# Kernel tuning notes

Measured on AMD Instinct MI355X. Metric: run time of the kernel, lower is better.

Reference implementation:

```python
import jax, jax.numpy as jnp
from jax import lax

D_MODEL = 1024
BATCH = 8
SEQ = 4096
DEPTH = 4

GRID_W = 64
CTX_LEN = 256
HEAD_DIM = 64
A_HEADS = 6
A_W = A_HEADS * HEAD_DIM
W_LORA = 64
A_LORA = 64
G_LORA = 128
A_COLS = 3 * A_W + W_LORA + A_LORA + G_LORA
B_GROUPS = 4
B_W = B_GROUPS * HEAD_DIM
CHUNK = 128
B_COLS = 2 * B_W
C_HEADS = 6
C_KV_HEADS = 2
C_GROUP = C_HEADS // C_KV_HEADS
C_W = C_HEADS * HEAD_DIM
C_KV_W = C_KV_HEADS * HEAD_DIM
C_COLS = C_W + 2 * C_KV_W
Q_BLOCK = 128
ROPE_THETA = 10000.0
ROPE_PAIRS = HEAD_DIM // 4
MIX_W = A_W + B_W + C_W
IN_COLS = A_COLS + B_COLS + C_COLS
D_FF = -(-8 * D_MODEL // (3 * 256)) * 256
NORM_EPS = 1e-6
GN_EPS = 64e-5


def rmsnorm(x, g):
    xf = x.astype(jnp.float32)
    y = xf * lax.rsqrt(jnp.mean(xf * xf, axis=-1, keepdims=True) + NORM_EPS)
    return (y * g.astype(jnp.float32)).astype(x.dtype)


def modulate(h, shift, scale):
    return h * (1 + scale) + shift


def swiglu(h, w1, w2):
    gate, up = jnp.split(h @ w1, 2, axis=-1)
    return (jax.nn.silu(gate) * up) @ w2


def short_conv3(z, w):
    zp = jnp.pad(z, ((0, 0), (1, 1), (0, 0)))
    return zp[:, :-2] * w[0] + zp[:, 1:-1] * w[1] + zp[:, 2:] * w[2]


def rope1d(x, ang):
    half = x.shape[-1] // 2
    cos = jnp.cos(ang).astype(x.dtype)
    sin = jnp.sin(ang).astype(x.dtype)
    x1, x2 = x[..., :half], x[..., half:]
    return jnp.concatenate([x1 * cos - x2 * sin, x2 * cos + x1 * sin], axis=-1)


def rope2d(x, ang_row, ang_col):
    half = HEAD_DIM // 2
    return jnp.concatenate([rope1d(x[..., :half], ang_row[None, :, None, :]),
                            rope1d(x[..., half:], ang_col[None, :, None, :])], axis=-1)


def heads(t):
    return t.reshape(t.shape[:-1] + (t.shape[-1] // HEAD_DIM, HEAD_DIM))


def rwkv_prepare(zA, conv, w0, w_up, a0, a_up, g_up, k_k, k_a):
    zA = short_conv3(zA, conv)
    r, k, v, wd, ad, gd = jnp.split(
        zA, [A_W, 2 * A_W, 3 * A_W, 3 * A_W + W_LORA, 3 * A_W + W_LORA + A_LORA], axis=-1)
    w_pre = (w0[:, None, None, :] + jnp.einsum('btr,drc->dbtc', jnp.tanh(wd), w_up)).astype(jnp.float32)
    decay = jnp.exp(-jnp.exp(-jax.nn.softplus(-w_pre) - 0.5))
    a = jax.nn.sigmoid(a0[:, None, None, :] + jnp.einsum('btr,drc->dbtc', ad, a_up))
    g = jax.nn.sigmoid(gd) @ g_up
    kk = heads(k * k_k).astype(jnp.float32)
    kk = kk / jnp.maximum(jnp.sqrt(jnp.sum(kk * kk, axis=-1, keepdims=True)), 1e-12)
    k_dir = k[None] * (1 + (a - 1) * k_a)
    return heads(r), heads(decay), heads(k_dir), heads(v), kk, heads(a), g


def _two_dirs(fwd, bwd):
    return jnp.moveaxis(jnp.stack([fwd, jnp.flip(bwd, axis=1)]).astype(jnp.float32), 2, 0)


def rwkv_scan(r, decay, k_dir, v, kk, a, state0):
    def step(S, inp):
        r_t, w_t, k_t, v_t, kk_t, a_t = inp
        sa = jnp.einsum('dbhij,dbhj->dbhi', S, -kk_t)
        S = S * w_t[..., None, :] + sa[..., :, None] * (kk_t * a_t)[..., None, :] + v_t[..., :, None] * k_t[..., None, :]
        return S, jnp.einsum('dbhij,dbhj->dbhi', S, r_t)
    xs = (_two_dirs(r, r), _two_dirs(decay[0], decay[1]), _two_dirs(k_dir[0], k_dir[1]),
          _two_dirs(v, v), _two_dirs(kk, kk), _two_dirs(a[0], a[1]))
    S, y = lax.scan(step, state0, xs)
    y = jnp.moveaxis(y, 0, 2)
    return y[0] + jnp.flip(y[1], axis=1), S


def rwkv_output(y_sum, r, k_dir, v, g, r_k, ln_g, ln_b, dtype):
    mu = jnp.mean(y_sum, axis=-1, keepdims=True)
    var = jnp.mean(jnp.square(y_sum - mu), axis=-1, keepdims=True)
    yn = ((y_sum - mu) * lax.rsqrt(var + GN_EPS)).reshape(y_sum.shape[:2] + (A_W,))
    yn = yn * ln_g.astype(jnp.float32) + ln_b.astype(jnp.float32)
    bonus = jnp.sum((r[None] * k_dir * r_k).astype(jnp.float32), axis=(0, -1))[..., None] * v.astype(jnp.float32)
    out = (yn + bonus.reshape(yn.shape)) * g.astype(jnp.float32)
    return out.astype(dtype)


def spatial_gate(zB, norm_g, sg_w, sg_b):
    zB = jax.nn.gelu(zB)
    u, v = jnp.split(zB, 2, axis=-1)
    n_b, t = v.shape[:2]
    v = rmsnorm(v.reshape(n_b, t, B_GROUPS, HEAD_DIM), norm_g.reshape(B_GROUPS, HEAD_DIM))
    v = v.reshape(n_b, t // CHUNK, CHUNK, B_GROUPS, HEAD_DIM)
    mixed = jnp.einsum('gpq,bnqgc->bnpgc', sg_w, v) + sg_b.T[:, :, None]
    return u * mixed.reshape(n_b, t, B_W)


def _split_qkv(zC):
    q, k, v = jnp.split(zC, [C_W, C_W + C_KV_W], axis=-1)
    return heads(q), heads(k), heads(v)


def _attend(q, keys, vals):
    s = jnp.einsum('bqhgd,bkhd->bhgqk', q, keys).astype(jnp.float32) * (HEAD_DIM ** -0.5)
    p = jax.nn.softmax(s, axis=-1).astype(vals.dtype)
    return jnp.einsum('bhgqk,bkhd->bqhgd', p, vals)


def gqa_attention(zC, zCc, q_g, k_g, ang_row, ang_col, need_ctx_out):
    q, k, v = _split_qkv(zC)
    qc, kc, vc = _split_qkv(zCc)
    q = rope2d(rmsnorm(q, q_g), ang_row, ang_col)
    k = rope2d(rmsnorm(k, k_g), ang_row, ang_col)
    kc = rmsnorm(kc, k_g)
    k_all = jnp.concatenate([k, kc], axis=1)
    v_all = jnp.concatenate([v, vc], axis=1)
    n_b, t = q.shape[:2]
    qb = q.reshape(n_b, t // Q_BLOCK, Q_BLOCK, C_KV_HEADS, C_GROUP, HEAD_DIM).swapaxes(0, 1)
    o = lax.map(lambda qblk: _attend(qblk, k_all, v_all), qb)
    o = o.swapaxes(0, 1).reshape(n_b, t, C_W)
    oc = None
    if need_ctx_out:
        qc = rmsnorm(qc, q_g).reshape(qc.shape[:2] + (C_KV_HEADS, C_GROUP, HEAD_DIM))
        oc = _attend(qc, kc, vc).reshape(qc.shape[:2] + (C_W,))
    return o, oc


def hybrid_layer(x, xc, c_act, cc_act, ang_row, ang_col, need_ctx_out,
                 n1, n2, ada_w, ada_b, w_in, conv, w0, w_up, a0, a_up, g_up, k_k, k_a, r_k,
                 ln_g, ln_b, sg_norm, sg_w, sg_b, q_g, k_g, w_out, w1, w2):
    sh1, sc1, g1, sh2, sc2, g2 = jnp.split((c_act @ ada_w + ada_b)[:, None, :], 6, axis=-1)
    shc1, scc1, gc1, shc2, scc2, gc2 = jnp.split(cc_act @ ada_w + ada_b, 6, axis=-1)
    z = modulate(rmsnorm(x, n1), sh1, sc1) @ w_in
    zc = modulate(rmsnorm(xc, n1), shc1, scc1) @ w_in
    zA, zB, zC = jnp.split(z, [A_COLS, A_COLS + B_COLS], axis=-1)
    zAc, zBc, zCc = jnp.split(zc, [A_COLS, A_COLS + B_COLS], axis=-1)

    pa = (conv, w0, w_up, a0, a_up, g_up, k_k, k_a)
    rc, dc, kdc, vcc, kkc, ac, gcA = rwkv_prepare(zAc, *pa)
    state0 = jnp.zeros((2, x.shape[0], A_HEADS, HEAD_DIM, HEAD_DIM), jnp.float32)
    yc, state_ctx = rwkv_scan(rc, dc, kdc, vcc, kkc, ac, state0)
    r, d, kd, v, kk, a, gA = rwkv_prepare(zA, *pa)
    y, _ = rwkv_scan(r, d, kd, v, kk, a, state_ctx)
    oA = rwkv_output(y, r, kd, v, gA, r_k, ln_g, ln_b, x.dtype)
    oB = spatial_gate(zB, sg_norm, sg_w, sg_b)
    oC, oCc = gqa_attention(zC, zCc, q_g, k_g, ang_row, ang_col, need_ctx_out)

    x = x + g1 * (jnp.concatenate([oA, oB, oC], axis=-1) @ w_out)
    x = x + g2 * swiglu(modulate(rmsnorm(x, n2), sh2, sc2), w1, w2)
    if need_ctx_out:
        oAc = rwkv_output(yc, rc, kdc, vcc, gcA, r_k, ln_g, ln_b, xc.dtype)
        oBc = spatial_gate(zBc, sg_norm, sg_w, sg_b)
        xc = xc + gc1 * (jnp.concatenate([oAc, oBc, oCc], axis=-1) @ w_out)
        xc = xc + gc2 * swiglu(modulate(rmsnorm(xc, n2), shc2, scc2), w1, w2)
    return x, xc


def setup_inputs(seed: int = 0) -> dict:
    key = jax.random.key(seed)
    ks = jax.random.split(key, 32)
    f32 = jnp.float32

    def nrm(k, shape, scale):
        return jax.random.normal(k, shape, f32) * scale

    conv_base = jnp.array([0.25, 0.8, 0.25], f32)[None, :, None]
    return {
        "x": nrm(ks[0], (BATCH, SEQ, D_MODEL), 1.0),
        "c": nrm(ks[1], (BATCH, D_MODEL), 1.0),
        "ctx": nrm(ks[2], (BATCH, CTX_LEN, D_MODEL), 1.0),
        "c_ctx": nrm(ks[3], (D_MODEL,), 1.0),
        "norm1_g": 1.0 + nrm(ks[4], (DEPTH, D_MODEL), 0.05),
        "norm2_g": 1.0 + nrm(ks[5], (DEPTH, D_MODEL), 0.05),
        "ada_w": nrm(ks[6], (DEPTH, D_MODEL, 6 * D_MODEL), 0.5 * D_MODEL ** -0.5),
        "ada_b": nrm(ks[7], (DEPTH, 6 * D_MODEL), 0.02),
        "w_in": nrm(ks[8], (DEPTH, D_MODEL, IN_COLS), D_MODEL ** -0.5),
        "rwkv_conv": conv_base + nrm(ks[9], (DEPTH, 3, A_COLS), 0.05),
        "rwkv_w0": jax.random.uniform(ks[10], (DEPTH, 2, A_W), f32, -5.0, 0.5),
        "rwkv_w_up": nrm(ks[11], (DEPTH, 2, W_LORA, A_W), 0.5 * W_LORA ** -0.5),
        "rwkv_a0": nrm(ks[12], (DEPTH, 2, A_W), 0.5),
        "rwkv_a_up": nrm(ks[13], (DEPTH, 2, A_LORA, A_W), 0.5 * A_LORA ** -0.5),
        "rwkv_g_up": nrm(ks[14], (DEPTH, G_LORA, A_W), G_LORA ** -0.5),
        "rwkv_k_k": 0.85 + nrm(ks[15], (DEPTH, A_W), 0.05),
        "rwkv_k_a": 1.0 + nrm(ks[16], (DEPTH, A_W), 0.05),
        "rwkv_r_k": nrm(ks[17], (DEPTH, A_HEADS, HEAD_DIM), 0.1),
        "rwkv_ln_g": 1.0 + nrm(ks[18], (DEPTH, A_W), 0.05),
        "rwkv_ln_b": nrm(ks[19], (DEPTH, A_W), 0.02),
        "sg_norm_g": 1.0 + nrm(ks[20], (DEPTH, B_W), 0.05),
        "sg_w": nrm(ks[21], (DEPTH, B_GROUPS, CHUNK, CHUNK), CHUNK ** -0.5),
        "sg_b": 1.0 + nrm(ks[22], (DEPTH, B_GROUPS, CHUNK), 0.05),
        "q_norm_g": 1.0 + nrm(ks[23], (DEPTH, HEAD_DIM), 0.05),
        "k_norm_g": 1.0 + nrm(ks[24], (DEPTH, HEAD_DIM), 0.05),
        "w_out": nrm(ks[25], (DEPTH, MIX_W, D_MODEL), MIX_W ** -0.5),
        "ffn_w1": nrm(ks[26], (DEPTH, D_MODEL, 2 * D_FF), D_MODEL ** -0.5),
        "ffn_w2": nrm(ks[27], (DEPTH, D_FF, D_MODEL), D_FF ** -0.5),
        "final_norm_g": 1.0 + nrm(ks[28], (D_MODEL,), 0.05),
    }


def reference(x, c, ctx, c_ctx, norm1_g, norm2_g, ada_w, ada_b, w_in, rwkv_conv, rwkv_w0, rwkv_w_up,
              rwkv_a0, rwkv_a_up, rwkv_g_up, rwkv_k_k, rwkv_k_a, rwkv_r_k, rwkv_ln_g, rwkv_ln_b,
              sg_norm_g, sg_w, sg_b, q_norm_g, k_norm_g, w_out, ffn_w1, ffn_w2, final_norm_g):
    n_tok = x.shape[1]
    ROWS = n_tok // GRID_W
    row = jnp.repeat(jnp.arange(ROWS, dtype=jnp.float32), GRID_W)
    col = jnp.tile(jnp.arange(GRID_W, dtype=jnp.float32), ROWS)
    inv_freq = ROPE_THETA ** (-jnp.arange(ROPE_PAIRS, dtype=jnp.float32) / ROPE_PAIRS)
    ang_row = row[:, None] * inv_freq[None, :]
    ang_col = col[:, None] * inv_freq[None, :]
    c_act = jax.nn.silu(c)
    cc_act = jax.nn.silu(c_ctx)
# ... rest of the reference not shown
```

## Files before the change

kernel.hip:

```cpp
#include <hip/hip_runtime.h>
#include <hip/hip_bf16.h>
#include <hip/hip_cooperative_groups.h>
#include <cstdio>
namespace cg = cooperative_groups;

typedef __attribute__((ext_vector_type(8))) short bf16x8;
typedef __attribute__((ext_vector_type(4))) float f32x4;
typedef unsigned short u16;
typedef __attribute__((ext_vector_type(2))) float float2v;

#define DEV __device__ __forceinline__
DEV int tid_l() { int t = threadIdx.x; asm volatile("" : "+v"(t)); return t; }
DEV int bid_l() { int b = blockIdx.x; asm volatile("" : "+s"(b)); return b; }

constexpr int DM = 1024, NBATCH = 8, SEQ = 4096, DEPTH = 4, CTXL = 256;
constexpr int MC = NBATCH * CTXL;
constexpr int ML = NBATCH * SEQ;
constexpr int MT = MC + ML;
constexpr int INC = 2560, DFF = 2816;
constexpr int NMT = MT / 128;
#ifndef PROBE_MASK
#define PROBE_MASK 0
#endif
#define SCAN_REP 1
#define ATT_REP 1
#define SG_REP 1

struct P {
  const float *x, *c, *ctx, *c_ctx, *n1g, *n2g, *ada_w, *ada_b, *w_in, *conv, *w0, *w_up, *a0, *a_up, *g_up,
      *k_k, *k_a, *r_k, *ln_g, *ln_b, *sgn, *sg_w, *sg_b, *q_g, *k_g, *w_out, *w1, *w2, *fng;
  float* out;
  u16 *wIn, *wOut, *w1t, *w2t, *wUpT, *aUpT, *gUpT, *sgW;
  float *mods, *rope;
  int* cnt;
  float* xc;
  u16 *act, *z, *h, *vTl, *vTc;
  float *y, *bonus, *invn;
};

DEV u16 f2bf(float f) {
  unsigned u = __float_as_uint(f);
  u += 0x7fffu + ((u >> 16) & 1u);
  return (u16)(u >> 16);
}
DEV float bf2f(u16 h) { return __uint_as_float(((unsigned)h) << 16); }
DEV unsigned pk2(float a, float b) { return (unsigned)f2bf(a) | ((unsigned)f2bf(b) << 16); }
DEV float sigmoidf_(float x) { return __builtin_amdgcn_rcpf(1.f + __expf(-x)); }
DEV float siluf_(float x) { return x * __builtin_amdgcn_rcpf(1.f + __expf(-x)); }
DEV float geluf_(float x) {
  float u = 0.7978845608028654f * (x + 0.044715f * x * x * x);
  return 0.5f * x * (1.f + tanhf(u));
}
DEV int swz(int r, int ch) { return r * 128 + ((ch ^ ((r >> 1) & 7)) << 4); }

template <int CTRL>
DEV float dppf(float v) {
  return __int_as_float(__builtin_amdgcn_update_dpp(0, __float_as_int(v), CTRL, 0xF, 0xF, false));
}
DEV float red16_sum(float v) {
  v += dppf<0xB1>(v);
  v += dppf<0x4E>(v);
  v += dppf<0x141>(v);
  v += dppf<0x140>(v);
  return v;
}
DEV float red16_max(float v) {
  v = fmaxf(v, dppf<0xB1>(v));
  v = fmaxf(v, dppf<0x4E>(v));
  v = fmaxf(v, dppf<0x141>(v));
  v = fmaxf(v, dppf<0x140>(v));
  return v;
}
DEV float wave_sum(float v) {
#pragma unroll
  for (int o = 32; o >= 1; o >>= 1) v += __shfl_xor(v, o);
  return v;
}
DEV f32x4 mfma16(bf16x8 a, bf16x8 b, f32x4 c) { return __builtin_amdgcn_mfma_f32_16x16x32_bf16(a, b, c, 0, 0, 0); }

DEV void tr_tile(const float* __restrict__ src, u16* __restrict__ dst, int K, int N, int kt, int nt, bool il, float* lds) {
  const int tid = tid_l();
  const int k0 = kt * 64, n0 = nt * 64;
  {
    const int c = tid & 63, r0 = tid >> 6;
#pragma unroll 4
    for (int i = 0; i < 16; ++i) {
      int r = r0 + i * 4;
      lds[r * 65 + c] = src[(size_t)(k0 + r) * N + n0 + c];
    }
  }
  __syncthreads();
  {
    const int k = tid & 63, nn0 = tid >> 6;
#pragma unroll 4
    for (int i = 0; i < 16; ++i) {
      int n = nn0 + i * 4;
      int gn = n0 + n;
      int np = gn;
      if (il) {
        int j = gn < DFF ? gn : gn - DFF;
        np = (j >> 4) * 32 + (j & 15) + (gn < DFF ? 0 : 16);
      }
      dst[(size_t)np * K + k0 + k] = f2bf(lds[k * 65 + n]);
    }
  }
  __syncthreads();
}

DEV void phase0(const P& p, char* smem) {
  float* lds = (float*)smem;
  const int tid = tid_l();
  constexpr int C0 = 2560, C1 = C0 + 1024, C2 = C1 + 5632, C3 = C2 + 2816, C4 = C3 + 48, C5 = C4 + 48, C6 = C5 + 48,
                C7 = C6 + 64, C8 = C7 + 384, C9 = C8 + 1;
  for (int it = bid_l(); it < C9; it += gridDim.x) {
    if (it < C6) {
      const float* src; u16* dst; int K, N, kt, nt; bool il = false;
      if (it < C0) {
        int l = it / 640, r = it % 640;
        src = p.w_in + (size_t)l * 1024 * 2560; dst = p.wIn + (size_t)l * 2560 * 1024; K = 1024; N = 2560; kt = r / 40; nt = r % 40;
      } else if (it < C1) {
        int i2 = it - C0, l = i2 / 256, r = i2 % 256;
        src = p.w_out + (size_t)l * 1024 * 1024; dst = p.wOut + (size_t)l * 1024 * 1024; K = 1024; N = 1024; kt = r / 16; nt = r % 16;
      } else if (it < C2) {
        int i2 = it - C1, l = i2 / 1408, r = i2 % 1408;
        src = p.w1 + (size_t)l * 1024 * 5632; dst = p.w1t + (size_t)l * 5632 * 1024; K = 1024; N = 5632; kt = r / 88; nt = r % 88; il = true;
      } else if (it < C3) {
        int i2 = it - C2, l = i2 / 704, r = i2 % 704;
        src = p.w2 + (size_t)l * 2816 * 1024; dst = p.w2t + (size_t)l * 1024 * 2816; K = 2816; N = 1024; kt = r / 16; nt = r % 16;
      } else if (it < C4) {
        int i2 = it - C3, bb = i2 / 6;
        src = p.w_up + (size_t)bb * 64 * 384; dst = p.wUpT + (size_t)bb * 384 * 64; K = 64; N = 384; kt = 0; nt = i2 % 6;
      } else if (it < C5) {
        int i2 = it - C4, bb = i2 / 6;
        src = p.a_up + (size_t)bb * 64 * 384; dst = p.aUpT + (size_t)bb * 384 * 64; K = 64; N = 384; kt = 0; nt = i2 % 6;
      } else {
        int i2 = it - C5, l = i2 / 12, r = i2 % 12;
        src = p.g_up + (size_t)l * 128 * 384; dst = p.gUpT + (size_t)l * 384 * 128; K = 128; N = 384; kt = r / 6; nt = r % 6;
      }
      tr_tile(src, dst, K, N, kt, nt, il, lds);
    } else if (it < C7) {
      int i2 = it - C6;
      for (int i = 0; i < 16; ++i) {
        int e = i2 * 4096 + i * 256 + tid;
        p.sgW[e] = f2bf(p.sg_w[e]);
      }
    } else if (it < C8) {
      int i2 = it - C7, l = i2 / 96, cb = i2 % 96;
      for (int e = tid; e < 9 * 1024; e += 256) {
        int s = e >> 10, k = e & 1023;
        float v = s < 8 ? p.c[s * 1024 + k] : p.c_ctx[k];
        lds[e] = siluf_(v);
      }
      __syncthreads();
      const int col = tid & 63, kq = tid >> 6;
      const int n = cb * 64 + col;
      float acc[9];
#pragma unroll
      for (int s = 0; s < 9; ++s) acc[s] = 0.f;
      const float* wp = p.ada_w + (size_t)l * 1024 * 6144 + n;
#pragma unroll 4
      for (int k = kq * 256; k < kq * 256 + 256; ++k) {
        float w = wp[(size_t)k * 6144];
#pragma unroll
        for (int s = 0; s < 9; ++s) acc[s] += lds[s * 1024 + k] * w;
      }
      __syncthreads();
      float* red = lds + 9216;
#pragma unroll
      for (int s = 0; s < 9; ++s) red[(kq * 9 + s) * 64 + col] = acc[s];
      __syncthreads();
      for (int e = tid; e < 9 * 64; e += 256) {
        int s = e >> 6, cc = e & 63;
        float v = red[(0 * 9 + s) * 64 + cc] + red[(1 * 9 + s) * 64 + cc] + red[(2 * 9 + s) * 64 + cc] + red[(3 * 9 + s) * 64 + cc];
        int nn = cb * 64 + cc;
        p.mods[((size_t)l * 9 + s) * 6144 + nn] = v + p.ada_b[l * 6144 + nn];
      }
      __syncthreads();
    } else {
      for (int e = tid; e < 1024; e += 256) {
        int pos = e >> 4, i = e & 15;
        float inv = powf(10000.f, -(float)i / 16.f);
        float ang = (float)pos * inv;
        p.rope[e * 2] = cosf(ang);
        p.rope[e * 2 + 1] = sinf(ang);
      }
      if (tid < 64) p.cnt[tid] = 0;
    }
  }
}

DEV void norm_phase(const P& p, int l, const float* __restrict__ g, int shoff, int scoff, int row_lo, bool from_input) {
  const int tid = tid_l();
  const int lane = tid & 63;
  const int gw = bid_l() * 4 + (tid >> 6), nw = gridDim.x * 4;
  const float* lat = from_input ? p.x : p.out;
  const float* cx = from_input ? p.ctx : p.xc;
  for (int r0 = row_lo + gw; r0 < MT; r0 += 4 * nw) {
    float4 v[4][4];
#pragma unroll
// ... 415 lines not shown
      float* dv_ = (float*)(smem + SC_V + i3_ * 2048) + v_ts * RPB + v_ch * 8;                         \
      *(float4*)dv_ = lo_;                                                                             \
      *(float4*)(dv_ + 4) = hi_;                                                                       \
    }                                                                                                  \
  }
#define SC_STAGE2(CC)                                                                                  \
  {                                                                                                    \
    const int i3_ = (CC) % 3, i2_ = (CC)&1;                                                            \
    const ChunkPos cp_ = chunk_pos((CC), d, b);                                                        \
    f32x4 accW = f32x4{0.f, 0.f, 0.f, 0.f}, accA = f32x4{0.f, 0.f, 0.f, 0.f};                          \
    accW = mfma16(g_wd0, bW[0], accW);                                                                 \
    accW = mfma16(g_wd1, bW[1], accW);                                                                 \
    accA = mfma16(g_ad0, bA[0], accA);                                                                 \
    accA = mfma16(g_ad1, bA[1], accA);                                                                 \
    float bon_[4];                                                                                     \
    _Pragma("unroll") for (int j = 0; j < 4; ++j) {                                                    \
      const int ts = quad * 4 + j;                                                                     \
      float* kdp = (float*)(smem + SC_KD + i3_ * 4096) + ts * 64 + n2;                                 \
      const float kv = *kdp;                                                                           \
      const float rv = *((const float*)(smem + SC_R + i3_ * 4096) + ts * 64 + n2);                     \
      const float sg = sigmoidf_(w0v + accW[j]);                                                       \
      const float wv = __expf(-0.6065306597126334f * sg);                                              \
      const float av = sigmoidf_(a0v + accA[j]);                                                       \
      const float kn = kv * kkc * g_inv[j];                                                            \
      const float kd = kv * (1.f + (av - 1.f) * kac);                                                  \
      *((float*)(smem + SC_W + i2_ * 4096) + ts * 64 + n2) = wv;                                       \
      *((float*)(smem + SC_NKK + i2_ * 4096) + ts * 64 + n2) = -kn;                                    \
      *((float*)(smem + SC_KA + i2_ * 4096) + ts * 64 + n2) = kn * av;                                 \
      *kdp = kd;                                                                                       \
      bon_[j] = rv * kd * rkc;                                                                         \
    }                                                                                                  \
    _Pragma("unroll") for (int j = 0; j < 4; ++j) bon_[j] = red16_sum(bon_[j]);                        \
    if (l15 == 0 && part == 0) {                                                                       \
      _Pragma("unroll") for (int j = 0; j < 4; ++j)                                                    \
        p.bonus[(size_t)(cp_.rowbase + cp_.tlo + quad * 4 + j) * 48 + (d * 6 + h) * 4 + wid] = bon_[j]; \
    }                                                                                                  \
  }

  __builtin_amdgcn_s_setprio(3);
  SC_GLOAD1(0);
  SC_GLOAD2(0);
  SC_STAGE1(0);
  SC_GLOAD1(1);
  __syncthreads();
  SC_STAGE2(0);
  SC_STAGE1(1);
  SC_GLOAD1(2);
  SC_GLOAD2(1);
  __syncthreads();

  for (int c = 0; c < 272; ++c) {
    {
      const int i3 = c % 3, i2 = c & 1;
      const ChunkPos cp = chunk_pos(c, d, b);
      const float* pW = (const float*)(smem + SC_W + i2 * 4096) + j0;
      const float* pN = (const float*)(smem + SC_NKK + i2 * 4096) + j0;
      const float* pA = (const float*)(smem + SC_KA + i2 * 4096) + j0;
      const float* pD = (const float*)(smem + SC_KD + i3 * 4096) + j0;
      const float* pR = (const float*)(smem + SC_R + i3 * 4096) + j0;
      const float* pV = (const float*)(smem + SC_V + i3 * 2048) + rloc;
      float* yp = p.y + ((size_t)d * MT + cp.rowbase + cp.tlo) * 384 + h * 64 + irow;
      float yk0 = 0.f, yk1 = 0.f;
      constexpr int NQ = JL / 4;
      float4 cw[NQ], cn[NQ], ca[NQ], cd[NQ], cr[NQ];
      float cvi;
#define SC_LD(TS, W, N, A, D, R, VI)                                                             \
      _Pragma("unroll") for (int q = 0; q < NQ; ++q) {                                           \
        W[q] = *(const float4*)(pW + (TS)*64 + q * 4); N[q] = *(const float4*)(pN + (TS)*64 + q * 4); \
        A[q] = *(const float4*)(pA + (TS)*64 + q * 4); D[q] = *(const float4*)(pD + (TS)*64 + q * 4); \
        R[q] = *(const float4*)(pR + (TS)*64 + q * 4);                                           \
      }                                                                                          \
      VI = pV[(TS)*RPB];
      {
        const int ts0 = d ? 15 : 0;
        SC_LD(ts0, cw, cn, ca, cd, cr, cvi)
      }
#pragma unroll
      for (int si = 0; si < 16; ++si) {
        float4 xw[NQ], xn[NQ], xa[NQ], xd[NQ], xr[NQ];
        float xvi = 0.f;
        if (si + 1 < 16) {
          const int tsn = d ? 14 - si : si + 1;
          SC_LD(tsn, xw, xn, xa, xd, xr, xvi)
        }
        float2v sa2 = S2[0] * float2v{cn[0].x, cn[0].y};
        sa2 = S2[1] * float2v{cn[0].z, cn[0].w} + sa2;
        if constexpr (NQ == 2) {
          sa2 = S2[2] * float2v{cn[1].x, cn[1].y} + sa2;
          sa2 = S2[3] * float2v{cn[1].z, cn[1].w} + sa2;
        }
        const float sa = LPR == 16 ? red16_sum(sa2.x + sa2.y) : red8_sum(sa2.x + sa2.y);
        const float2v sav = float2v{sa, sa}, viv = float2v{cvi, cvi};
#pragma unroll
        for (int q = 0; q < NQ; ++q) {
          S2[2 * q] = S2[2 * q] * float2v{cw[q].x, cw[q].y} + (sav * float2v{ca[q].x, ca[q].y} + viv * float2v{cd[q].x, cd[q].y});
          S2[2 * q + 1] = S2[2 * q + 1] * float2v{cw[q].z, cw[q].w} + (sav * float2v{ca[q].z, ca[q].w} + viv * float2v{cd[q].z, cd[q].w});
        }
        float2v y2 = S2[0] * float2v{cr[0].x, cr[0].y};
        y2 = S2[1] * float2v{cr[0].z, cr[0].w} + y2;
        if constexpr (NQ == 2) {
          y2 = S2[2] * float2v{cr[1].x, cr[1].y} + y2;
          y2 = S2[3] * float2v{cr[1].z, cr[1].w} + y2;
        }
        const float yv = LPR == 16 ? red16_sum(y2.x + y2.y) : red8_sum(y2.x + y2.y);
        if (si < LPR) yk0 = (jq == si) ? yv : yk0;
        else yk1 = (jq == si - LPR) ? yv : yk1;
        if (si + 1 < 16) {
#pragma unroll
          for (int q = 0; q < NQ; ++q) { cw[q] = xw[q]; cn[q] = xn[q]; ca[q] = xa[q]; cd[q] = xd[q]; cr[q] = xr[q]; }
          cvi = xvi;
        }
      }
#undef SC_LD
      {
        const int tsa = d ? 15 - jq : jq;
        yp[(size_t)tsa * 384] = yk0;
        if constexpr (LPR == 8) {
          const int tsb = d ? 7 - jq : 8 + jq;
          yp[(size_t)tsb * 384] = yk1;
        }
      }
    }
    if (c + 1 < 272) SC_STAGE2(c + 1);
    if (c + 2 < 272) SC_STAGE1(c + 2);
    if (c + 3 < 272) SC_GLOAD1(c + 3);
    if (c + 2 < 272) SC_GLOAD2(c + 2);
    __syncthreads();
  }
  __builtin_amdgcn_s_setprio(0);
#undef SC_GLOAD1
#undef SC_GLOAD2
#undef SC_STAGE1
#undef SC_STAGE2
}

DEV void attn_item(const P& p, int item, char* smem) {
  const int tid = tid_l(), lane = tid & 63, wid = tid >> 6, l15 = lane & 15, quad = lane >> 4;
  bool lat = item < 1536;
  int b, hq, qb;
  if (lat) { b = item / 192; int rem = item % 192; hq = rem / 32; qb = rem % 32; }
  else { int i2 = item - 1536; b = i2 / 12; int rem = i2 % 12; hq = rem / 2; qb = rem % 2; }
  const int kvh = hq / 3;
  const int qrow0 = lat ? MC + b * 4096 + qb * 128 : b * 256 + qb * 128;
  const int nkt = lat ? 68 : 4;
  const float LOG2E = 1.4426950408889634f;

  bf16x8 qf[2][2];
#pragma unroll
  for (int mi = 0; mi < 2; ++mi)
#pragma unroll
    for (int ks = 0; ks < 2; ++ks)
      qf[mi][ks] = *(const bf16x8*)(p.z + (size_t)(qrow0 + wid * 32 + mi * 16 + l15) * INC + 1920 + hq * 64 + ks * 32 + quad * 8);

  f32x4 O[2][4];
  float mrow[2][4], lpart[2][4];
#pragma unroll
  for (int mi = 0; mi < 2; ++mi) {
#pragma unroll
    for (int nd = 0; nd < 4; ++nd) O[mi][nd] = f32x4{0.f, 0.f, 0.f, 0.f};
#pragma unroll
    for (int j = 0; j < 4; ++j) { mrow[mi][j] = -1e30f; lpart[mi][j] = 0.f; }
  }
  char* Ps = smem + 32768 + wid * 4096;
  const int lrow = tid >> 3, lch = tid & 7;
  uint4 rk0, rk1, rv0, rv1;
#define ATT_GLOAD(KT)                                                                         \
  {                                                                                           \
    const int kt_ = (KT);                                                                     \
    const u16* kp;                                                                            \
    const u16* vp;                                                                            \
    int vstride;                                                                              \
    if (lat && kt_ < 64) {                                                                    \
      kp = p.z + (size_t)(MC + b * 4096 + kt_ * 64) * INC + 2304 + kvh * 64;                  \
      vp = p.vTl + (size_t)((b * 2 + kvh) * 64) * SEQ + kt_ * 64;                             \
      vstride = SEQ;                                                                          \
    } else {                                                                                  \
      const int kc = lat ? kt_ - 64 : kt_;                                                    \
      kp = p.z + (size_t)(b * 256 + kc * 64) * INC + 2304 + kvh * 64;                         \
      vp = p.vTc + (size_t)((b * 2 + kvh) * 64) * CTXL + kc * 64;                             \
      vstride = CTXL;                                                                         \
    }                                                                                         \
    rk0 = *(const uint4*)(kp + (size_t)(lrow)*INC + lch * 8);                                 \
    rk1 = *(const uint4*)(kp + (size_t)(lrow + 32) * INC + lch * 8);                          \
    rv0 = *(const uint4*)(vp + (size_t)(lrow)*vstride + lch * 8);                             \
    rv1 = *(const uint4*)(vp + (size_t)(lrow + 32) * vstride + lch * 8);                      \
  }
#define ATT_LSTORE(BUF)                                     \
  {                                                         \
    char* Kb_ = smem + (BUF)*16384;                         \
    *(uint4*)(Kb_ + swz(lrow, lch)) = rk0;                  \
    *(uint4*)(Kb_ + swz(lrow + 32, lch)) = rk1;             \
    *(uint4*)(Kb_ + 8192 + swz(lrow, lch)) = rv0;           \
    *(uint4*)(Kb_ + 8192 + swz(lrow + 32, lch)) = rv1;      \
  }
  ATT_GLOAD(0);
  ATT_LSTORE(0);
  __syncthreads();
  for (int kt = 0; kt < nkt; ++kt) {
    const int buf = kt & 1;
    if (kt + 1 < nkt) ATT_GLOAD(kt + 1);
    const char* Kb = smem + buf * 16384;
    const char* Vb = Kb + 8192;
    f32x4 Sx[2][4];
#pragma unroll
    for (int mi = 0; mi < 2; ++mi)
#pragma unroll
      for (int ni = 0; ni < 4; ++ni) Sx[mi][ni] = f32x4{0.f, 0.f, 0.f, 0.f};
#pragma unroll
    for (int ks = 0; ks < 2; ++ks) {
      bf16x8 kf[4];
#pragma unroll
      for (int ni = 0; ni < 4; ++ni) kf[ni] = *(const bf16x8*)(Kb + swz(ni * 16 + l15, ks * 4 + quad));
#pragma unroll
      for (int mi = 0; mi < 2; ++mi)
#pragma unroll
        for (int ni = 0; ni < 4; ++ni) Sx[mi][ni] = mfma16(qf[mi][ks], kf[ni], Sx[mi][ni]);
    }
#pragma unroll
    for (int mi = 0; mi < 2; ++mi)
#pragma unroll
      for (int j = 0; j < 4; ++j) {
        float mx = fmaxf(fmaxf(Sx[mi][0][j], Sx[mi][1][j]), fmaxf(Sx[mi][2][j], Sx[mi][3][j]));
        mx = red16_max(mx);
        const float mnew = fmaxf(mrow[mi][j], mx);
        const float alpha = __builtin_amdgcn_exp2f((mrow[mi][j] - mnew) * LOG2E);
        mrow[mi][j] = mnew;
        const float mb = mnew * LOG2E;
        float ps = 0.f;
        const int prow = mi * 16 + quad * 4 + j;
#pragma unroll
        for (int ni = 0; ni < 4; ++ni) {
          float pv = __builtin_amdgcn_exp2f(Sx[mi][ni][j] * LOG2E - mb);
          ps += pv;
          *(u16*)(Ps + swz(prow, ni * 2 + (l15 >> 3)) + (l15 & 7) * 2) = f2bf(pv);
        }
        lpart[mi][j] = lpart[mi][j] * alpha + ps;
#pragma unroll
        for (int nd = 0; nd < 4; ++nd) O[mi][nd][j] *= alpha;
      }
    __builtin_amdgcn_fence(__ATOMIC_RELEASE, "wavefront");
    __builtin_amdgcn_wave_barrier();
    __builtin_amdgcn_fence(__ATOMIC_ACQUIRE, "wavefront");
#pragma unroll
    for (int ks = 0; ks < 2; ++ks) {
      bf16x8 pf[2], vf[4];
#pragma unroll
      for (int mi = 0; mi < 2; ++mi) pf[mi] = *(const bf16x8*)(Ps + swz(mi * 16 + l15, ks * 4 + quad));
#pragma unroll
      for (int nd = 0; nd < 4; ++nd) vf[nd] = *(const bf16x8*)(Vb + swz(nd * 16 + l15, ks * 4 + quad));
#pragma unroll
      for (int mi = 0; mi < 2; ++mi)
#pragma unroll
        for (int nd = 0; nd < 4; ++nd) O[mi][nd] = mfma16(pf[mi], vf[nd], O[mi][nd]);
    }
    if (kt + 1 < nkt) ATT_LSTORE(buf ^ 1);
    __syncthreads();
  }
#pragma unroll
  for (int mi = 0; mi < 2; ++mi)
#pragma unroll
    for (int j = 0; j < 4; ++j) {
      const float lsum = red16_sum(lpart[mi][j]);
      const float inv = 1.f / lsum;
      const int r = qrow0 + wid * 32 + mi * 16 + quad * 4 + j;
#pragma unroll
      for (int nd = 0; nd < 4; ++nd) p.act[(size_t)r * DM + 640 + hq * 64 + nd * 16 + l15] = f2bf(O[mi][nd][j] * inv);
    }
}

DEV void sgate_item(const P& p, int l, int ck, int g, char* smem) {
  const int tid = tid_l(), lane = tid & 63, wid = tid >> 6, l15 = lane & 15, quad = lane >> 4;
  const int m0 = ck * 128;
  u16* sVT = (u16*)smem;
  {
    const int q = tid >> 1, half = tid & 1;
    const u16* src = p.z + (size_t)(m0 + q) * INC + 1408 + 256 + g * 64 + half * 32;
    float v[32];
    float ss = 0.f;
#pragma unroll
    for (int cidx = 0; cidx < 4; ++cidx) {
      uint4 u = *(const uint4*)(src + cidx * 8);
      unsigned uu[4] = {u.x, u.y, u.z, u.w};
#pragma unroll
      for (int e = 0; e < 4; ++e) {
        float f0 = geluf_(bf2f((u16)(uu[e] & 0xffff)));
        float f1 = geluf_(bf2f((u16)(uu[e] >> 16)));
        v[cidx * 8 + e * 2] = f0;
        v[cidx * 8 + e * 2 + 1] = f1;
        ss += f0 * f0 + f1 * f1;
      }
    }
    ss += __shfl_xor(ss, 1);
    const float rstd = rsqrtf(ss * (1.f / 64.f) + 1e-6f);
    const float* gn = p.sgn + l * 256 + g * 64 + half * 32;
#pragma unroll
    for (int e = 0; e < 32; ++e) sVT[(half * 32 + e) * 136 + q] = f2bf(v[e] * rstd * gn[e]);
  }
  __syncthreads();
  f32x4 acc[2][4];
#pragma unroll
  for (int mi = 0; mi < 2; ++mi)
#pragma unroll
    for (int ni = 0; ni < 4; ++ni) acc[mi][ni] = f32x4{0.f, 0.f, 0.f, 0.f};
  const u16* Wg = p.sgW + (size_t)(l * 4 + g) * 128 * 128;
#pragma unroll
  for (int ks = 0; ks < 4; ++ks) {
    bf16x8 a[2], bb[4];
#pragma unroll
    for (int mi = 0; mi < 2; ++mi) a[mi] = *(const bf16x8*)(Wg + (size_t)(wid * 32 + mi * 16 + l15) * 128 + ks * 32 + quad * 8);
#pragma unroll
    for (int ni = 0; ni < 4; ++ni) bb[ni] = *(const bf16x8*)(sVT + (ni * 16 + l15) * 136 + ks * 32 + quad * 8);
#pragma unroll
    for (int mi = 0; mi < 2; ++mi)
#pragma unroll
      for (int ni = 0; ni < 4; ++ni) acc[mi][ni] = mfma16(a[mi], bb[ni], acc[mi][ni]);
  }
#pragma unroll
  for (int mi = 0; mi < 2; ++mi)
#pragma unroll
    for (int j = 0; j < 4; ++j) {
      const int pr = wid * 32 + mi * 16 + quad * 4 + j;
      const float bias = p.sg_b[(size_t)(l * 4 + g) * 128 + pr];
#pragma unroll
      for (int ni = 0; ni < 4; ++ni) {
        const int c = ni * 16 + l15;
        float u = geluf_(bf2f(p.z[(size_t)(m0 + pr) * INC + 1408 + g * 64 + c]));
        p.act[(size_t)(m0 + pr) * DM + 384 + g * 64 + c] = f2bf(u * (acc[mi][ni][j] + bias));
      }
    }
  __syncthreads();
}

DEV void mix_phase(const P& p, int l, char* smem, int cidx) {
  __shared__ int s_item;
  const bool last = (l == DEPTH - 1);
  const int n_attn = last ? 1536 : 1632;
  const int ck_lo = last ? 16 : 0;
  const int n_sg = (NMT - ck_lo) * 4;
  const int total = SCAN_ITEMS + n_attn + n_sg;
  const int bid = bid_l();
  bool first = bid < SCAN_ITEMS;
  for (;;) {
    int it;
    if (first) {
      it = bid;
      first = false;
    } else {
      if (tid_l() == 0) s_item = SCAN_ITEMS + atomicAdd(p.cnt + cidx, 1);
      __syncthreads();
      it = s_item;
      __syncthreads();
    }
    if (it >= total) break;
    if (it < SCAN_ITEMS) {
      int nr = SCAN_REP; asm volatile("" : "+s"(nr));
      for (int rr = 0; rr < nr; ++rr) scan_item(p, l, it, smem);
    } else if (it < SCAN_ITEMS + n_attn) {
      int nr = ATT_REP; asm volatile("" : "+s"(nr));
      for (int rr = 0; rr < nr; ++rr) { attn_item(p, it - SCAN_ITEMS, smem); __syncthreads(); }
    } else {
      int i2 = it - SCAN_ITEMS - n_attn;
      int nr = SG_REP; asm volatile("" : "+s"(nr));
      for (int rr = 0; rr < nr; ++rr) sgate_item(p, l, ck_lo + (i2 >> 2), i2 & 3, smem);
    }
  }
}

DEV void apost_phase(const P& p, int l, int mt_lo, char* smem) {
  const int tid = tid_l(), lane = tid & 63, wid = tid >> 6, l15 = lane & 15, quad = lane >> 4;
  const int nit = (NMT - mt_lo) * 6;
  for (int it = bid_l(); it < nit; it += gridDim.x) {
    const int mt = mt_lo + it / 6;
    const int hh = it % 6;
    const int m0 = mt * 128;
    bf16x8 a[2][4];
#pragma unroll
    for (int mi = 0; mi < 2; ++mi)
#pragma unroll
      for (int ks = 0; ks < 4; ++ks)
        a[mi][ks] = *(const bf16x8*)(p.z + (size_t)(m0 + wid * 32 + mi * 16 + l15) * INC + 1280 + ks * 32 + quad * 8);
    {
      f32x4 acc[2][4];
#pragma unroll
      for (int mi = 0; mi < 2; ++mi)
#pragma unroll
        for (int ni = 0; ni < 4; ++ni) acc[mi][ni] = f32x4{0.f, 0.f, 0.f, 0.f};
#pragma unroll
      for (int ks = 0; ks < 4; ++ks) {
        bf16x8 bb[4];
#pragma unroll
        for (int ni = 0; ni < 4; ++ni)
          bb[ni] = *(const bf16x8*)(p.gUpT + ((size_t)l * 384 + hh * 64 + ni * 16 + l15) * 128 + ks * 32 + quad * 8);
#pragma unroll
        for (int mi = 0; mi < 2; ++mi)
#pragma unroll
          for (int ni = 0; ni < 4; ++ni) acc[mi][ni] = mfma16(a[mi][ks], bb[ni], acc[mi][ni]);
      }
      float lg[4], lb[4];
#pragma unroll
      for (int ni = 0; ni < 4; ++ni) {
        const int c = hh * 64 + ni * 16 + l15;
        lg[ni] = p.ln_g[l * 384 + c];
        lb[ni] = p.ln_b[l * 384 + c];
      }
#pragma unroll
      for (int mi = 0; mi < 2; ++mi)
#pragma unroll
        for (int j = 0; j < 4; ++j) {
          const int r = m0 + wid * 32 + mi * 16 + quad * 4 + j;
          float ys[4], vv[4];
          float sm = 0.f;
#pragma unroll
          for (int ni = 0; ni < 4; ++ni) {
            const int c = hh * 64 + ni * 16 + l15;
            ys[ni] = p.y[(size_t)r * 384 + c] + p.y[((size_t)MT + r) * 384 + c];
            vv[ni] = bf2f(p.z[(size_t)r * INC + 768 + c]);
            sm += ys[ni];
          }
          const float4 bq0 = *(const float4*)(p.bonus + (size_t)r * 48 + hh * 4);
          const float4 bq1 = *(const float4*)(p.bonus + (size_t)r * 48 + (6 + hh) * 4);
// ... 189 lines not shown
```

Measured before the change: 12.23 ms.

## Compute transposed attention scores to keep P in registers, use hardware bf16 pack

The attention item now computes S^T (keys as rows) by swapping MFMA operands, so each lane holds a full query column of scores. The softmax row max and sum need only two cross-lane shuffles, and the probabilities can be packed directly into MFMA B-operand registers. This removes the per-wave LDS round trip for P and its wave barrier. V fragments are read as split 8-byte LDS loads to match the new operand layout, and outputs are written as packed 4-element stores. Float-to-bf16 conversion switches from manual rounding to the compiler's vector convert builtin, which may lower to a hardware pack instruction.

New measurement: 12.15 ms. About the same (-0.7%).

```diff
diff --git a/kernel.hip b/kernel.hip
--- a/kernel.hip
+++ b/kernel.hip
@@ -38,13 +38,15 @@
   float *y, *bonus, *invn;
 };
 
-DEV u16 f2bf(float f) {
-  unsigned u = __float_as_uint(f);
-  u += 0x7fffu + ((u >> 16) & 1u);
-  return (u16)(u >> 16);
-}
+typedef __attribute__((ext_vector_type(2))) __bf16 bf16x2v;
+typedef __attribute__((ext_vector_type(2))) float f32x2v;
+DEV unsigned pk2(float a, float b) {
+  f32x2v v = {a, b};
+  bf16x2v r = __builtin_convertvector(v, bf16x2v);
+  return *(unsigned*)&r;
+}
+DEV u16 f2bf(float f) { return (u16)(pk2(f, 0.f) & 0xffffu); }
 DEV float bf2f(u16 h) { return __uint_as_float(((unsigned)h) << 16); }
-DEV unsigned pk2(float a, float b) { return (unsigned)f2bf(a) | ((unsigned)f2bf(b) << 16); }
 DEV float sigmoidf_(float x) { return __builtin_amdgcn_rcpf(1.f + __expf(-x)); }
 DEV float siluf_(float x) { return x * __builtin_amdgcn_rcpf(1.f + __expf(-x)); }
 DEV float geluf_(float x) {
@@ -766,16 +768,15 @@
     for (int ks = 0; ks < 2; ++ks)
       qf[mi][ks] = *(const bf16x8*)(p.z + (size_t)(qrow0 + wid * 32 + mi * 16 + l15) * INC + 1920 + hq * 64 + ks * 32 + quad * 8);
 
-  f32x4 O[2][4];
-  float mrow[2][4], lpart[2][4];
+  f32x4 Ot[2][4];
+  float mrow[2], lpart[2];
 #pragma unroll
   for (int mi = 0; mi < 2; ++mi) {
 #pragma unroll
-    for (int nd = 0; nd < 4; ++nd) O[mi][nd] = f32x4{0.f, 0.f, 0.f, 0.f};
-#pragma unroll
-    for (int j = 0; j < 4; ++j) { mrow[mi][j] = -1e30f; lpart[mi][j] = 0.f; }
-  }
-  char* Ps = smem + 32768 + wid * 4096;
+    for (int nd = 0; nd < 4; ++nd) Ot[mi][nd] = f32x4{0.f, 0.f, 0.f, 0.f};
+    mrow[mi] = -1e30f;
+    lpart[mi] = 0.f;
+  }
   const int lrow = tid >> 3, lch = tid & 7;
   uint4 rk0, rk1, rv0, rv1;
 #define ATT_GLOAD(KT)                                                                         \
@@ -815,11 +816,11 @@
     if (kt + 1 < nkt) ATT_GLOAD(kt + 1);
     const char* Kb = smem + buf * 16384;
     const char* Vb = Kb + 8192;
-    f32x4 Sx[2][4];
+    f32x4 St[2][4];
 #pragma unroll
     for (int mi = 0; mi < 2; ++mi)
 #pragma unroll
-      for (int ni = 0; ni < 4; ++ni) Sx[mi][ni] = f32x4{0.f, 0.f, 0.f, 0.f};
+      for (int ni = 0; ni < 4; ++ni) St[mi][ni] = f32x4{0.f, 0.f, 0.f, 0.f};
 #pragma unroll
     for (int ks = 0; ks < 2; ++ks) {
       bf16x8 kf[4];
@@ -828,58 +829,79 @@
 #pragma unroll
       for (int mi = 0; mi < 2; ++mi)
 #pragma unroll
-        for (int ni = 0; ni < 4; ++ni) Sx[mi][ni] = mfma16(qf[mi][ks], kf[ni], Sx[mi][ni]);
-    }
-#pragma unroll
-    for (int mi = 0; mi < 2; ++mi)
-#pragma unroll
-      for (int j = 0; j < 4; ++j) {
-        float mx = fmaxf(fmaxf(Sx[mi][0][j], Sx[mi][1][j]), fmaxf(Sx[mi][2][j], Sx[mi][3][j]));
-        mx = red16_max(mx);
-        const float mnew = fmaxf(mrow[mi][j], mx);
-        const float alpha = __builtin_amdgcn_exp2f((mrow[mi][j] - mnew) * LOG2E);
-        mrow[mi][j] = mnew;
-        const float mb = mnew * LOG2E;
-        float ps = 0.f;
-        const int prow = mi * 16 + quad * 4 + j;
-#pragma unroll
-        for (int ni = 0; ni < 4; ++ni) {
-          float pv = __builtin_amdgcn_exp2f(Sx[mi][ni][j] * LOG2E - mb);
-          ps += pv;
-          *(u16*)(Ps + swz(prow, ni * 2 + (l15 >> 3)) + (l15 & 7) * 2) = f2bf(pv);
-        }
-        lpart[mi][j] = lpart[mi][j] * alpha + ps;
-#pragma unroll
-        for (int nd = 0; nd < 4; ++nd) O[mi][nd][j] *= alpha;
-      }
-    __builtin_amdgcn_fence(__ATOMIC_RELEASE, "wavefront");
-    __builtin_amdgcn_wave_barrier();
-    __builtin_amdgcn_fence(__ATOMIC_ACQUIRE, "wavefront");
-#pragma unroll
-    for (int ks = 0; ks < 2; ++ks) {
-      bf16x8 pf[2], vf[4];
-#pragma unroll
-      for (int mi = 0; mi < 2; ++mi) pf[mi] = *(const bf16x8*)(Ps + swz(mi * 16 + l15, ks * 4 + quad));
-#pragma unroll
-      for (int nd = 0; nd < 4; ++nd) vf[nd] = *(const bf16x8*)(Vb + swz(nd * 16 + l15, ks * 4 + quad));
+        for (int ni = 0; ni < 4; ++ni) St[mi][ni] = mfma16(kf[ni], qf[mi][ks], St[mi][ni]);
+    }
+    bf16x8 pf[2][2];
+#pragma unroll
+    for (int mi = 0; mi < 2; ++mi) {
+      float mx = St[mi][0][0];
+#pragma unroll
+      for (int ni = 0; ni < 4; ++ni)
+#pragma unroll
+        for (int jj = 0; jj < 4; ++jj) mx = fmaxf(mx, St[mi][ni][jj]);
+      mx = fmaxf(mx, __shfl_xor(mx, 16));
+      mx = fmaxf(mx, __shfl_xor(mx, 32));
+      const float mnew = fmaxf(mrow[mi], mx);
+      const float alpha = __builtin_amdgcn_exp2f((mrow[mi] - mnew) * LOG2E);
+      mrow[mi] = mnew;
+      const float mb = mnew * LOG2E;
+      float ps = 0.f;
+      float pv[4][4];
+#pragma unroll
+      for (int ni = 0; ni < 4; ++ni)
+#pragma unroll
+        for (int jj = 0; jj < 4; ++jj) {
+          pv[ni][jj] = __builtin_amdgcn_exp2f(St[mi][ni][jj] * LOG2E - mb);
+          ps += pv[ni][jj];
+        }
+      lpart[mi] = lpart[mi] * alpha + ps;
+#pragma unroll
+      for (int nd = 0; nd < 4; ++nd) {
+        Ot[mi][nd][0] *= alpha; Ot[mi][nd][1] *= alpha; Ot[mi][nd][2] *= alpha; Ot[mi][nd][3] *= alpha;
+      }
+#pragma unroll
+      for (int s2 = 0; s2 < 2; ++s2) {
+        union { unsigned u[4]; bf16x8 v; } pk;
+        pk.u[0] = pk2(pv[2 * s2][0], pv[2 * s2][1]);
+        pk.u[1] = pk2(pv[2 * s2][2], pv[2 * s2][3]);
+        pk.u[2] = pk2(pv[2 * s2 + 1][0], pv[2 * s2 + 1][1]);
+        pk.u[3] = pk2(pv[2 * s2 + 1][2], pv[2 * s2 + 1][3]);
+        pf[mi][s2] = pk.v;
+      }
+    }
+#pragma unroll
+    for (int s2 = 0; s2 < 2; ++s2) {
+      bf16x8 vf[4];
+#pragma unroll
+      for (int nd = 0; nd < 4; ++nd) {
+        const int drow = nd * 16 + l15;
+        union { uint2 h[2]; bf16x8 v; } vv;
+        vv.h[0] = *(const uint2*)(Vb + swz(drow, 4 * s2 + (quad >> 1)) + (quad & 1) * 8);
+        vv.h[1] = *(const uint2*)(Vb + swz(drow, 4 * s2 + 2 + (quad >> 1)) + (quad & 1) * 8);
+        vf[nd] = vv.v;
+      }
 #pragma unroll
       for (int mi = 0; mi < 2; ++mi)
 #pragma unroll
-        for (int nd = 0; nd < 4; ++nd) O[mi][nd] = mfma16(pf[mi], vf[nd], O[mi][nd]);
+        for (int nd = 0; nd < 4; ++nd) Ot[mi][nd] = mfma16(vf[nd], pf[mi][s2], Ot[mi][nd]);
     }
     if (kt + 1 < nkt) ATT_LSTORE(buf ^ 1);
     __syncthreads();
   }
-#pragma unroll
-  for (int mi = 0; mi < 2; ++mi)
-#pragma unroll
-    for (int j = 0; j < 4; ++j) {
-      const float lsum = red16_sum(lpart[mi][j]);
-      const float inv = 1.f / lsum;
-      const int r = qrow0 + wid * 32 + mi * 16 + quad * 4 + j;
-#pragma unroll
-      for (int nd = 0; nd < 4; ++nd) p.act[(size_t)r * DM + 640 + hq * 64 + nd * 16 + l15] = f2bf(O[mi][nd][j] * inv);
-    }
+#undef ATT_GLOAD
+#undef ATT_LSTORE
+#pragma unroll
+  for (int mi = 0; mi < 2; ++mi) {
+    float lsum = lpart[mi];
+    lsum += __shfl_xor(lsum, 16);
+    lsum += __shfl_xor(lsum, 32);
+    const float inv = 1.f / lsum;
+    const int r = qrow0 + wid * 32 + mi * 16 + l15;
+#pragma unroll
+    for (int nd = 0; nd < 4; ++nd)
+      *(uint2*)(p.act + (size_t)r * DM + 640 + hq * 64 + nd * 16 + quad * 4) =
+          make_uint2(pk2(Ot[mi][nd][0] * inv, Ot[mi][nd][1] * inv), pk2(Ot[mi][nd][2] * inv, Ot[mi][nd][3] * inv));
+  }
 }
 
 DEV void sgate_item(const P& p, int l, int ck, int g, char* smem) {
```
